# Optimization experiments

Hardware: AMD Instinct MI355X
Metric: run time of the kernel (lower is better)

Reference implementation:

```python
"""Hybrid bidirectional encoder layer (Griffin-style parallel gated branches).

Inputs:
  x   (BATCH, SEQ, D_MODEL) float32 residual stream
  mem (BATCH, N_MEM, D_MODEL) float32 fixed memory tokens
  per-layer parameters stacked over a leading DEPTH axis, plus final norm gain.
Output:
  (BATCH, SEQ, D_MODEL) float32

Per layer:
  h += W_out( sig(g_a) * Up_a(GQA(qk-rmsnorm, 2-D axial rotary)) + sig(g_p) * Up_p(MultiScalePool) )
  h += CrossAttn(rmsnorm(h), rmsnorm(mem))
  h += W2 relu(W1 rmsnorm(h))^2
then a final RMSNorm.
"""
import jax, jax.numpy as jnp
from jax import lax
import numpy as np

D_MODEL = 1024
BATCH = 16
SEQ = 2048
DEPTH = 1

N_MEM = 256
GRID_W = 64
HEAD_DIM = 64
N_Q_HEADS = D_MODEL // 128
N_KV_HEADS = N_Q_HEADS // 4
Q_PER_KV = N_Q_HEADS // N_KV_HEADS
ATTN_WIDTH = N_Q_HEADS * HEAD_DIM
KV_WIDTH = N_KV_HEADS * HEAD_DIM
POOL_WINDOWS = (2, 4, 8, 16)
N_POOL_GROUPS = len(POOL_WINDOWS)
POOL_WIDTH = D_MODEL // 2
POOL_GROUP = POOL_WIDTH // N_POOL_GROUPS
N_BRANCHES = 2
IN_WIDTH = ATTN_WIDTH + 2 * KV_WIDTH + POOL_WIDTH + N_BRANCHES * D_MODEL
Q_BLOCK = 128
ROPE_THETA = 10000.0
ROPE_AXIS_DIM = HEAD_DIM // 2
ROPE_FREQS = ROPE_AXIS_DIM // 2
N_X_HEADS = 4
X_HEAD_DIM = D_MODEL // N_X_HEADS
D_FF = 4 * D_MODEL
EPS = 1e-6


def rmsnorm(x, g):
    xf = x.astype(jnp.float32)
    y = xf * lax.rsqrt(jnp.mean(xf * xf, axis=-1, keepdims=True) + EPS)
    return (y * g.astype(jnp.float32)).astype(x.dtype)


def axial_rope_tables(seq_len):
    rows = seq_len // GRID_W
    row = jnp.repeat(jnp.arange(rows), GRID_W)
    col = jnp.tile(jnp.arange(GRID_W), rows)
    inv = ROPE_THETA ** (-jnp.arange(0, ROPE_AXIS_DIM, 2, dtype=jnp.float32) / ROPE_AXIS_DIM)
    ang = jnp.stack([row, col], axis=1).astype(jnp.float32)[:, :, None] * inv
    return jnp.cos(ang)[:, None, :, None, :], jnp.sin(ang)[:, None, :, None, :]


def apply_rope(x, cos, sin):
    b, s, h, _ = x.shape
    xr = x.reshape(b, s, h, 2, 2, ROPE_FREQS).astype(jnp.float32)
    rot = jnp.stack([-xr[..., 1, :], xr[..., 0, :]], axis=-2)
    return (xr * cos + rot * sin).reshape(x.shape).astype(x.dtype)


def gqa_block_attention(q, k, v):
    b, s, kvh, g, hd = q.shape
    nb = s // Q_BLOCK
    qb = q.reshape(b, nb, Q_BLOCK, kvh, g, hd).transpose(1, 0, 2, 3, 4, 5)
    scale = HEAD_DIM ** -0.5

    def one_block(q_blk):
        sc = jnp.einsum('bqkgd,bskd->bkgqs', q_blk, k).astype(jnp.float32) * scale
        p = jax.nn.softmax(sc, axis=-1).astype(v.dtype)
        return jnp.einsum('bkgqs,bskd->bqkgd', p, v)

    o = lax.map(one_block, qb)
    return o.transpose(1, 0, 2, 3, 4, 5).reshape(b, s, kvh * g * hd)


def multiscale_pool(u):
    b, s, ng, c = u.shape
    uf = u.astype(jnp.float32)
    csum = jnp.concatenate([jnp.zeros((b, 1, ng, c), jnp.float32), jnp.cumsum(uf, axis=1)], axis=1)
    t = jnp.arange(s)
    outs = []
    for gi, w in enumerate(POOL_WINDOWS):
        lo = jnp.clip(t - w // 2, 0, s)
        hi = jnp.clip(t + (w - w // 2), 0, s)
        win_sum = csum[:, hi, gi] - csum[:, lo, gi]
        cnt = (hi - lo).astype(jnp.float32)[None, :, None]
        outs.append(win_sum / cnt - uf[:, :, gi])
    return jnp.stack(outs, axis=2).astype(u.dtype)


def setup_inputs(seed: int = 0) -> dict:
    key = jax.random.key(seed)
    ks = jax.random.split(key, 24)
    f32 = jnp.float32

    def w(k, shape, fan_in):
        return jax.random.normal(k, shape, f32) * (fan_in ** -0.5)

    def gain(k, shape):
        return 1.0 + 0.02 * jax.random.normal(k, shape, f32)

    L = DEPTH
    return {
        "x": jax.random.normal(ks[0], (BATCH, SEQ, D_MODEL), f32),
        "mem": jax.random.normal(ks[1], (BATCH, N_MEM, D_MODEL), f32),
        "g_mix": gain(ks[2], (L, D_MODEL)),
        "w_in": w(ks[3], (L, D_MODEL, IN_WIDTH), D_MODEL),
        "b_gate": 0.01 * jax.random.normal(ks[4], (L, N_BRANCHES * D_MODEL), f32),
        "g_q": gain(ks[5], (L, HEAD_DIM)),
        "g_k": gain(ks[6], (L, HEAD_DIM)),
        "w_attn_up": w(ks[7], (L, ATTN_WIDTH, D_MODEL), ATTN_WIDTH),
        "pool_w": w(ks[8], (L, N_POOL_GROUPS, POOL_GROUP, POOL_GROUP), POOL_GROUP),
        "pool_scale": gain(ks[9], (L, POOL_WIDTH)),
        "w_pool_up": w(ks[10], (L, POOL_WIDTH, D_MODEL), POOL_WIDTH),
        "w_out": w(ks[11], (L, D_MODEL, D_MODEL), D_MODEL),
        "g_cross": gain(ks[12], (L, D_MODEL)),
        "g_mem": gain(ks[13], (L, D_MODEL)),
        "w_xq": w(ks[14], (L, D_MODEL, D_MODEL), D_MODEL),
        "w_xkv": w(ks[15], (L, D_MODEL, 2 * D_MODEL), D_MODEL),
        "w_xo": w(ks[16], (L, D_MODEL, D_MODEL), D_MODEL),
        "g_ffn": gain(ks[17], (L, D_MODEL)),
        "w_ff1": w(ks[18], (L, D_MODEL, D_FF), D_MODEL),
        "w_ff2": w(ks[19], (L, D_FF, D_MODEL), D_FF),
        "g_final": gain(ks[20], (D_MODEL,)),
    }


def reference(x, mem, g_mix, w_in, b_gate, g_q, g_k, w_attn_up, pool_w, pool_scale, w_pool_up,
              w_out, g_cross, g_mem, w_xq, w_xkv, w_xo, g_ffn, w_ff1, w_ff2, g_final):
    b, s, d = x.shape
    m_len = mem.shape[1]
    cos, sin = axial_rope_tables(s)
    h = x
    for l in range(DEPTH):
        n1 = rmsnorm(h, g_mix[l])
        proj = n1 @ w_in[l]
        q, k, v, u, gates = jnp.split(
            proj,
            np.cumsum([ATTN_WIDTH, KV_WIDTH, KV_WIDTH, POOL_WIDTH]).tolist(),
            axis=-1)
        q = rmsnorm(q.reshape(b, s, N_Q_HEADS, HEAD_DIM), g_q[l])
        k = rmsnorm(k.reshape(b, s, N_KV_HEADS, HEAD_DIM), g_k[l])
        q = apply_rope(q, cos, sin).reshape(b, s, N_KV_HEADS, Q_PER_KV, HEAD_DIM)
        k = apply_rope(k, cos, sin)
        v = v.reshape(b, s, N_KV_HEADS, HEAD_DIM)
        a = gqa_block_attention(q, k, v) @ w_attn_up[l]
        pooled = multiscale_pool(u.reshape(b, s, N_POOL_GROUPS, POOL_GROUP))
        pm = jnp.einsum('bsgc,gcd->bsgd', pooled, pool_w[l]).reshape(b, s, POOL_WIDTH)
        p = (pm * pool_scale[l]) @ w_pool_up[l]
        gt = jax.nn.sigmoid(gates + b_gate[l])
        g_a, g_p = jnp.split(gt, 2, axis=-1)
        h = h + (g_a * a + g_p * p) @ w_out[l]

        n2 = rmsnorm(h, g_cross[l])
        mn = rmsnorm(mem, g_mem[l])
        xq = (n2 @ w_xq[l]).reshape(b, s, N_X_HEADS, X_HEAD_DIM)
        xk, xv = jnp.split((mn @ w_xkv[l]).reshape(b, m_len, 2, N_X_HEADS, X_HEAD_DIM), 2, axis=2)
        xk, xv = xk[:, :, 0], xv[:, :, 0]
        sc = jnp.einsum('bshd,bmhd->bhsm', xq, xk).astype(jnp.float32) * (X_HEAD_DIM ** -0.5)
        pr = jax.nn.softmax(sc, axis=-1).astype(xv.dtype)
        xo = jnp.einsum('bhsm,bmhd->bshd', pr, xv).reshape(b, s, d)
        h = h + xo @ w_xo[l]

        n3 = rmsnorm(h, g_ffn[l])
        h = h + jnp.square(jax.nn.relu(n3 @ w_ff1[l])) @ w_ff2[l]
    return rmsnorm(h, g_final)
```

## Files before the change

kernel.hip:

```cpp
#include <hip/hip_runtime.h>
#include <hip/hip_cooperative_groups.h>
#include <hip/hip_bf16.h>
#include <cstdio>
#include <cstdint>
#include <cmath>
namespace cg = cooperative_groups;

#ifndef MK_PER_PHASE
#define MK_PER_PHASE 0
#endif

constexpr int DM = 1024, NB = 16, SEQ = 2048, TOK = NB * SEQ, NMEM = 256, MTOK = NB * NMEM;
constexpr int INW = 3328, DFF = 4096;
constexpr float EPS = 1e-6f;
constexpr float LOG2E = 1.4426950408889634f;
constexpr float QSCALE = 0.125f * LOG2E;
constexpr float XSCALE = 0.0625f * LOG2E;

namespace pg8 {
#define PG8_LAS __attribute__((address_space(3)))
typedef unsigned short bf16_t;
typedef short bf16x8 __attribute__((ext_vector_type(8)));
typedef float f32x4 __attribute__((ext_vector_type(4)));
typedef float f32x2 __attribute__((ext_vector_type(2)));
// ... 15 lines not shown
#define PG8_FENCE() asm volatile("" ::: "memory")

__device__ __forceinline__ void remap_tile(int wgid, int nM, int nN, int& pm, int& pn) {
    const int nwg = nM * nN;
    { const int q = nwg / NXCD, r = nwg % NXCD, xcd = wgid % NXCD, off = wgid / NXCD; wgid = (xcd < r ? xcd * (q + 1) : r * (q + 1) + (xcd - r) * q) + off; }
    const int nig = WGM * nN, gid = wgid / nig, fm = gid * WGM, gsz = (nM - fm) < WGM ? (nM - fm) : WGM;
    pm = fm + ((wgid % nig) % gsz); pn = (wgid % nig) / gsz;
}

struct ProbMN {
    const bf16_t* A; const bf16_t* B; int nM, nN, G, c; int K, lda, ldb, mid; long a_pm, a_pn, b_pb, b_pn;
    __device__ __forceinline__ bool next(int i, Unit& u) const {
        const long L = (long)i * G + c; if (L >= (long)nM * nN) return false;
        remap_tile((int)L, nM, nN, u.pm, u.pn); u.id = 0; return true; }
    __device__ __forceinline__ const char* aptr(const Unit& u) const { return (const char*)(A + (size_t)u.pm * a_pm + (size_t)u.pn * a_pn); }
    __device__ __forceinline__ const char* bptr(const Unit& u) const { return (const char*)(B + (size_t)(u.pm >> 3) * b_pb + (size_t)u.pn * b_pn); }
};
__device__ __forceinline__ ProbMN make_plain(const bf16_t* A, const bf16_t* Bt, int M, int N, int K, int G, int c) {
    ProbMN p; p.A = A; p.B = Bt; p.nM = M / BM; p.nN = N / BM; p.G = G; p.c = c; p.K = K; p.lda = K; p.ldb = K; p.mid = -1;
    p.a_pm = (long)BM * K; p.a_pn = 0; p.b_pb = 0; p.b_pn = (long)BM * K; return p; }

template <long OFF_N1, long OFF_WIN, long OFF_MN, long OFF_WXKV> struct ProbP1 {
    const char* ws; int G, c; int K, lda, ldb, mid;
    static constexpr int NPROJ = 128 * 13, NXK = 64, NXV = 64;
    __device__ __forceinline__ bool next(int i, Unit& u) const {
        const int L = i * G + c; if (L >= NPROJ + NXK + NXV) return false;
        if (L < NPROJ) { remap_tile(L, 128, 13, u.pm, u.pn); u.id = 0; }
        else if (L < NPROJ + NXK) { const int e = L - NPROJ; u.pm = e >> 2; u.pn = e & 3; u.id = 1; }
        else { const int e = L - NPROJ - NXK; u.pm = e >> 4; u.pn = e & 15; u.id = 2; }
        return true; }
    __device__ __forceinline__ const char* aptr(const Unit& u) const {
        const long off = u.id == 0 ? OFF_N1 : (u.id == 1 ? OFF_MN : OFF_WXKV + 1024L * 1024 * 2); return ws + off + (long)u.pm * (256 * 1024 * 2); }
    __device__ __forceinline__ const char* bptr(const Unit& u) const {
        const long off = u.id == 0 ? OFF_WIN : (u.id == 1 ? OFF_WXKV : OFF_MN); return ws + off + (long)u.pn * (256 * 1024 * 2); }
};

typedef f32x4 Acc[2][2][4][2];

__device__ __forceinline__ void store_tile_bf16_np(const Acc& acc, bf16_t* base, int ldc, int wr, int wc, int fr, int fq) {
#pragma unroll
    for (int ai = 0; ai < 2; ++ai)
#pragma unroll
        for (int m = 0; m < 4; ++m) { bf16_t* rowp = base + (size_t)(ai * HALF + wr * 64 + m * 16 + fr) * ldc + wc * 32 + 4 * fq;
#pragma unroll
            for (int bj = 0; bj < 2; ++bj)
#pragma unroll
                for (int n = 0; n < 2; ++n) { const f32x4 v = acc[ai][bj][m][n]; u32x2 w; w.x = pk_bf16(v[0], v[1]); w.y = pk_bf16(v[2], v[3]); *(u32x2*)(rowp + bj * HALF + n * 16) = w; } }
}

struct EpiP1 {
    static constexpr bool PERM = false, AFTER_DRAIN = false, HAS_MID = false;
    bf16_t *Q, *Kb, *Vb, *U, *Gt, *XK, *XVT; const float *bgate, *gq, *gk, *rope;
    __device__ __forceinline__ void mid(Acc&, const Unit&, int, int, int, int) const {}
    __device__ __forceinline__ void qk_rope(Acc& acc, const Unit& u, int wr, int wc, int fr, int fq, PG8_LAS float* xch, int wid, int bj, const float* gain, float oscale, bf16_t* out, int ldo, int ocol0) const {
#pragma unroll
        for (int ai = 0; ai < 2; ++ai)
#pragma unroll
            for (int m = 0; m < 4; ++m) {
                const f32x4 a = acc[ai][bj][m][0], b = acc[ai][bj][m][1];
                float s = (a[0] * a[0] + a[1] * a[1]) + (a[2] * a[2] + a[3] * a[3]) + (b[0] * b[0] + b[1] * b[1]) + (b[2] * b[2] + b[3] * b[3]);
                s += __shfl_xor(s, 16); s += __shfl_xor(s, 32);
                if (fq == 0) xch[wid * 128 + (ai * 4 + m) * 16 + fr] = s;
            }
        asm volatile("s_waitcnt lgkmcnt(0)" ::: "memory"); __builtin_amdgcn_s_barrier(); PG8_FENCE();
        const int axis = wc & 1;
        const int d0 = axis * 32 + 4 * fq;
        const f32x4 g0 = *(const f32x4*)(gain + d0), g1 = *(const f32x4*)(gain + d0 + 16);
        const int gridrow0 = (u.pm & 7) * 4 + wr;
#pragma unroll
        for (int ai = 0; ai < 2; ++ai)
#pragma unroll
            for (int m = 0; m < 4; ++m) {
                const int xi = (ai * 4 + m) * 16 + fr;
                const float tot = xch[wid * 128 + xi] + xch[(wid ^ 1) * 128 + xi];
                const float rs = __builtin_amdgcn_rsqf(tot * (1.0f / 64.0f) + EPS) ;
// ... 22 lines not shown
                        for (int n = 0; n < 2; ++n) { const f32x4 v = acc[ai][1][m][n]; u32x2 w; w.x = pk_bf16(v[0], v[1]); w.y = pk_bf16(v[2], v[3]); *(u32x2*)(rowp + n * 16) = w; } }
            } else if (u.pn < 5) {
                store_tile_bf16_np(acc, U + (size_t)u.pm * BM * 512 + (u.pn - 3) * 256, 512, wr, wc, fr, fq);
            } else {
                const int gc0 = (u.pn - 5) * 256 + wc * 32 + 4 * fq;
                f32x4 bv[2][2];
#pragma unroll
                for (int bj = 0; bj < 2; ++bj)
#pragma unroll
                    for (int n = 0; n < 2; ++n) bv[bj][n] = *(const f32x4*)(bgate + gc0 + bj * HALF + n * 16);
#pragma unroll
                for (int ai = 0; ai < 2; ++ai)
#pragma unroll
                    for (int m = 0; m < 4; ++m) { bf16_t* rowp = Gt + (size_t)(u.pm * BM + ai * HALF + wr * 64 + m * 16 + fr) * 2048 + gc0;
#pragma unroll
                        for (int bj = 0; bj < 2; ++bj)
#pragma unroll
                            for (int n = 0; n < 2; ++n) { f32x4 z = acc[ai][bj][m][n] + bv[bj][n]; f32x4 s;
#pragma unroll
                                for (int j = 0; j < 4; ++j) { const float zz = fminf(fmaxf(z[j], -30.f), 30.f); s[j] = __builtin_amdgcn_rcpf(1.0f + __builtin_amdgcn_exp2f(-zz * LOG2E)); }
                                u32x2 w; w.x = pk_bf16(s[0], s[1]); w.y = pk_bf16(s[2], s[3]); *(u32x2*)(rowp + bj * HALF + n * 16) = w; }
                        PG8_FENCE(); }
            }
        } else if (u.id == 1) {
            store_tile_bf16_np(acc, XK + (size_t)u.pm * BM * 1024 + u.pn * 256, 1024, wr, wc, fr, fq);
        } else {
            store_tile_bf16_np(acc, XVT + (size_t)u.pm * BM * 4096 + u.pn * 256, 4096, wr, wc, fr, fq);
        }
    }
};

struct EpiMix {
    static constexpr bool PERM = true, AFTER_DRAIN = false, HAS_MID = true;
    const bf16_t* Gt; bf16_t* MIX;
    __device__ __forceinline__ void mid(Acc& acc, const Unit& u, int wr, int wc, int fr, int fq) const { PG8_OPAQUE(fr);
#pragma unroll
        for (int ai = 0; ai < 2; ++ai) {
            u32x4 ga[4][2], gp[4][2];
#pragma unroll
            for (int m = 0; m < 4; ++m) { const bf16_t* grow = Gt + (size_t)(u.pm * BM + ai * HALF + wr * 64 + m * 16 + fr) * 2048 + u.pn * 256 + wc * 32 + 8 * fq;
#pragma unroll
                for (int bj = 0; bj < 2; ++bj) { ga[m][bj] = *(const u32x4*)(grow + bj * HALF); gp[m][bj] = *(const u32x4*)(grow + 1024 + bj * HALF); } }
#pragma unroll
            for (int m = 0; m < 4; ++m)
#pragma unroll
                for (int bj = 0; bj < 2; ++bj) { const u32x4 a = ga[m][bj], p = gp[m][bj];
                    f32x4 r0, r1;
                    r0[0] = bf_lo(a.x) * __builtin_amdgcn_rcpf(bf_lo(p.x)); r0[1] = bf_hi(a.x) * __builtin_amdgcn_rcpf(bf_hi(p.x));
                    r0[2] = bf_lo(a.y) * __builtin_amdgcn_rcpf(bf_lo(p.y)); r0[3] = bf_hi(a.y) * __builtin_amdgcn_rcpf(bf_hi(p.y));
                    r1[0] = bf_lo(a.z) * __builtin_amdgcn_rcpf(bf_lo(p.z)); r1[1] = bf_hi(a.z) * __builtin_amdgcn_rcpf(bf_hi(p.z));
// ... 65 lines not shown
            for (int m = 0; m < 4; ++m) p4[ai][m] = *(const f32x4*)(SS + (size_t)(u.pm * BM + ai * HALF + wr * 64 + m * 16 + fr) * 16 + 4 * fq);
#pragma unroll
        for (int ai = 0; ai < 2; ++ai)
#pragma unroll
            for (int m = 0; m < 4; ++m) { const f32x4 q = p4[ai][m]; float s = (q[0] + q[1]) + (q[2] + q[3]); s += __shfl_xor(s, 16); s += __shfl_xor(s, 32);
                rsv[ai][m] = __builtin_amdgcn_rsqf(s * (1.0f / 1024.0f) + EPS) * scale; }
#pragma unroll
        for (int ai = 0; ai < 2; ++ai)
#pragma unroll
            for (int m = 0; m < 4; ++m) { const float rs = rsv[ai][m];
                bf16_t* rowp = O + (size_t)(u.pm * BM + ai * HALF + wr * 64 + m * 16 + fr) * ldc + u.pn * 256 + wc * 32 + 8 * fq;
#pragma unroll
                for (int bj = 0; bj < 2; ++bj) { f32x4 a = acc[ai][bj][m][0] * rs, b = acc[ai][bj][m][1] * rs;
                    if (ACT == 1) {
#pragma unroll
                        for (int j = 0; j < 4; ++j) { const float x = fmaxf(a[j], 0.f), y = fmaxf(b[j], 0.f); a[j] = x * x; b[j] = y * y; } }
                    u32x4 w; w.x = pk_bf16(a[0], a[1]); w.y = pk_bf16(a[2], a[3]); w.z = pk_bf16(b[0], b[1]); w.w = pk_bf16(b[2], b[3]);
                    *(u32x4*)(rowp + bj * HALF) = w; } }
    }
};

struct EpiPlain {
    static constexpr bool PERM = true, AFTER_DRAIN = false, HAS_MID = false;
    bf16_t* O; int ldc;
    __device__ __forceinline__ void mid(Acc&, const Unit&, int, int, int, int) const {}
    __device__ __forceinline__ void operator()(Acc& acc, const Unit& u, int wr, int wc, int fr, int fq, PG8_LAS float*, int) const { PG8_OPAQUE(fr);
#pragma unroll
        for (int ai = 0; ai < 2; ++ai)
#pragma unroll
            for (int m = 0; m < 4; ++m) { bf16_t* rowp = O + (size_t)(u.pm * BM + ai * HALF + wr * 64 + m * 16 + fr) * ldc + u.pn * 256 + wc * 32 + 8 * fq;
#pragma unroll
                for (int bj = 0; bj < 2; ++bj) { const f32x4 a = acc[ai][bj][m][0], b = acc[ai][bj][m][1];
                    u32x4 w; w.x = pk_bf16(a[0], a[1]); w.y = pk_bf16(a[2], a[3]); w.z = pk_bf16(b[0], b[1]); w.w = pk_bf16(b[2], b[3]);
                    *(u32x4*)(rowp + bj * HALF) = w; } }
    }
};

struct EpiSoftmax {
    static constexpr bool PERM = true, AFTER_DRAIN = false, HAS_MID = false;
    bf16_t* P;
    __device__ __forceinline__ void mid(Acc&, const Unit&, int, int, int, int) const {}
    __device__ __forceinline__ void operator()(Acc& acc, const Unit& u, int wr, int wc, int fr, int fq, PG8_LAS float* xch, int) const { PG8_OPAQUE(fr);
        PG8_LAS float* xmax = xch; PG8_LAS float* xsum = xch + 1024;
#pragma unroll
        for (int ai = 0; ai < 2; ++ai)
#pragma unroll
            for (int m = 0; m < 4; ++m) { float mx = -INFINITY;
#pragma unroll
                for (int bj = 0; bj < 2; ++bj)
#pragma unroll
                    for (int n = 0; n < 2; ++n) { const f32x4 v = acc[ai][bj][m][n]; mx = fmaxf(mx, fmaxf(fmaxf(v[0], v[1]), fmaxf(v[2], v[3]))); }
                mx = fmaxf(mx, __shfl_xor(mx, 16)); mx = fmaxf(mx, __shfl_xor(mx, 32));
                if (fq == 0) xmax[(ai * HALF + wr * 64 + m * 16 + fr) * 4 + wc] = mx; }
        asm volatile("s_waitcnt lgkmcnt(0)" ::: "memory"); __builtin_amdgcn_s_barrier(); PG8_FENCE();
#pragma unroll
        for (int ai = 0; ai < 2; ++ai)
#pragma unroll
            for (int m = 0; m < 4; ++m) { const int rl = ai * HALF + wr * 64 + m * 16 + fr; const f32x4 m4 = *(const PG8_LAS f32x4*)(xmax + rl * 4);
                const float mx = fmaxf(fmaxf(m4[0], m4[1]), fmaxf(m4[2], m4[3])); float s = 0.f;
#pragma unroll
                for (int bj = 0; bj < 2; ++bj)
#pragma unroll
                    for (int n = 0; n < 2; ++n) { f32x4 v = acc[ai][bj][m][n];
#pragma unroll
                        for (int j = 0; j < 4; ++j) { v[j] = __builtin_amdgcn_exp2f(v[j] - mx); s += v[j]; }
                        acc[ai][bj][m][n] = v; }
// ... 339 lines not shown
    asm volatile("s_waitcnt lgkmcnt(0)":::"memory");
    #pragma unroll
    for(int i=0;i<4;++i){const int row=i*8+(lane>>3),ch=lane&7; const u32x4 v=*(const u32x4*)(stg+row*64+ch*8); ATTN_STORE16(Ow+(long)row*OP+ch*8,v);} }
  asm volatile("s_waitcnt lgkmcnt(0)\n\ts_barrier":::"memory");
  #undef DMA_K
  #undef DMA_V
  #undef CMASK
  #undef START
  #undef RESC
  #undef ROT
}
constexpr int ATTN_LDS_BYTES=LDS_BYTES;
template<int THRL=8> __device__ __forceinline__ void attn_phase(char*lds,const bf16*Q,const bf16*K,const bf16*V,bf16*O,int vcu,int G){
  for(int u=vcu;u<BATCH*NHEAD*(SEQ/QB);u+=G){ const int grp=u>>5, r=u&31; const int b=grp>>1, kvh=grp&1, hq=r>>3, qb=r&7; attn_unit<THRL>(b,kvh*4+hq,qb,Q,K,V,O,lds); }
}
#undef SBAR
#undef WAIT_BAR
}

constexpr size_t MiB = 1u << 20;
constexpr size_t WS_CTL = 0, CTL_ZERO_BYTES = 16384;
constexpr size_t WS_ROPE = 1 * MiB, WS_SS = 2 * MiB;
constexpr size_t WS_WIN = 4 * MiB, WS_WXKV = 11 * MiB, WS_WCAT = 15 * MiB, WS_WOUT = 17 * MiB, WS_WXQ = 19 * MiB, WS_WXO = 21 * MiB, WS_WFF1 = 23 * MiB, WS_WFF2 = 31 * MiB;
constexpr size_t WS_MN = 40 * MiB, WS_XK = 48 * MiB, WS_XVT = 56 * MiB, WS_HB = 64 * MiB;
constexpr size_t WS_R1 = 128 * MiB;
constexpr size_t WS_R2 = 192 * MiB;
constexpr size_t WS_R3 = 256 * MiB;
constexpr size_t WS_G = 320 * MiB;
constexpr size_t WS_F = 128 * MiB;
constexpr size_t WS_END = 448 * MiB;

constexpr int NWAVES = 8;
constexpr int RING_BYTES = 131072, XCH_OFF = RING_BYTES, MISC_OFF = XCH_OFF + 8192, LDS_BYTES = 147456;
#define GAS __attribute__((address_space(1)))
#define LAS __attribute__((address_space(3)))
typedef unsigned short bf16;
typedef unsigned v4u __attribute__((ext_vector_type(4)));
typedef float f32x4 __attribute__((ext_vector_type(4)));

__device__ __forceinline__ unsigned f2bf(float f) { unsigned u = __builtin_bit_cast(unsigned, f); return (u + 0x7fffu + ((u >> 16) & 1u)) >> 16; }
__device__ __forceinline__ unsigned pk2(float lo, float hi) { return f2bf(lo) | (f2bf(hi) << 16); }
__device__ __forceinline__ float wave_sum(float v) {
#pragma unroll
    for (int o = 1; o < 64; o <<= 1) v += __shfl_xor(v, o);
    return v;
}
#define LDS_WAIT() asm volatile("s_waitcnt lgkmcnt(0)" ::: "memory")
// ... 98 lines not shown
        if (old + 1u == (gen + 1u) * nloc) {
            __builtin_amdgcn_fence(__ATOMIC_RELEASE, "agent");
            asm volatile("s_waitcnt vmcnt(0)" ::: "memory");
            const unsigned og = xb_add(&bar[XB_TOP], 1u);
            const unsigned tg = og / nx;
            if (og + 1u == (tg + 1u) * nx) xb_add(&bar[XB_TOPGEN], 1u);
            else XB_SPIN(xb_ld(&bar[XB_TOPGEN]) == tg, bar);
            __builtin_amdgcn_fence(__ATOMIC_ACQUIRE, "agent");
            xb_add(&bar[XB_XGEN(b.x)], 1u);
            asm volatile("s_waitcnt vmcnt(0)" ::: "memory");
        } else {
            XB_SPIN(xb_ld(&bar[XB_XGEN(b.x)]) == gen, bar);
            __builtin_amdgcn_fence(__ATOMIC_ACQUIRE, "agent");
            asm volatile("s_waitcnt vmcnt(0)" ::: "memory");
        }
    }
    __syncthreads();
}

struct Args {
    const float* in[21]; float* out; unsigned char* ws; int ph_lo, ph_hi;
};
enum { I_X = 0, I_MEM, I_GMIX, I_WIN, I_BGATE, I_GQ, I_GK, I_WATTN, I_POOLW, I_PSCALE, I_WPOOL, I_WOUT, I_GCROSS, I_GMEM, I_WXQ, I_WXKV, I_WXO, I_GFFN, I_WFF1, I_WFF2, I_GFINAL };
constexpr int N_PHASES = 12;

__global__ void __launch_bounds__(NWAVES * 64, 2) mega_fwd(Args args) {
    extern __shared__ __attribute__((aligned(16))) unsigned char lds[];
    LAS unsigned char* ldsp = (LAS unsigned char*)lds;
    LAS float* xch = (LAS float*)(ldsp + XCH_OFF);
    const int tid = threadIdx.x, lane = tid & 63, wave = __builtin_amdgcn_readfirstlane(tid >> 6);
    const int G = gridDim.x; const int bx = blockIdx.x;
    const int vcu = (G % 8 == 0) ? (bx % 8) * (G / 8) + bx / 8 : bx;
    unsigned char* ws = args.ws;
    const int lo = args.ph_lo, hi = args.ph_hi;
    bf16* Win_t = (bf16*)(ws + WS_WIN); bf16* Wxkv_t = (bf16*)(ws + WS_WXKV); bf16* Wcat_t = (bf16*)(ws + WS_WCAT); bf16* Wout_t = (bf16*)(ws + WS_WOUT);
    bf16* Wxq_t = (bf16*)(ws + WS_WXQ); bf16* Wxo_t = (bf16*)(ws + WS_WXO); bf16* Wff1_t = (bf16*)(ws + WS_WFF1); bf16* Wff2_t = (bf16*)(ws + WS_WFF2);
    float* ROPE = (float*)(ws + WS_ROPE); float* SS = (float*)(ws + WS_SS);
    bf16* MNb = (bf16*)(ws + WS_MN); bf16* XK = (bf16*)(ws + WS_XK); bf16* XVT = (bf16*)(ws + WS_XVT); bf16* HB = (bf16*)(ws + WS_HB);
    bf16* N1 = (bf16*)(ws + WS_R1); bf16* AP = (bf16*)(ws + WS_R1); bf16* Pm = (bf16*)(ws + WS_R1);
    bf16* Qb = (bf16*)(ws + WS_R2); bf16* Kb = (bf16*)(ws + WS_R2 + 32 * MiB); bf16* Vb = (bf16*)(ws + WS_R2 + 40 * MiB); bf16* MIX = (bf16*)(ws + WS_R2); bf16* XO = (bf16*)(ws + WS_R2);
    bf16* Ub = (bf16*)(ws + WS_R3); bf16* XQ = (bf16*)(ws + WS_R3);
    bf16* Gt = (bf16*)(ws + WS_G); bf16* Fb = (bf16*)(ws + WS_F);
    float* OUT = args.out;

    volatile LAS unsigned* MISC = (volatile LAS unsigned*)(ldsp + MISC_OFF);
    if (tid < 32) MISC[tid] = 0u;
    __syncthreads();
    XcdBarrier bar; bar.bar = (unsigned*)(ws + WS_CTL); bar.x = 0; bar.st = nullptr;
    if (!MK_PER_PHASE) bar = xcd_barrier_post((unsigned*)(ws + WS_CTL), MISC + 8);
    if (hi > 1000) cg::this_grid().sync();
#ifndef PHASE_MASK
#define PHASE_MASK 0xFFF
#endif
#define IN(k) (((PHASE_MASK >> (k)) & 1) && lo <= (k) && (k) < hi)
#ifndef REPEAT_MASK
#define REPEAT_MASK 0
#endif
#ifndef EXTRA_SYNCS
#define EXTRA_SYNCS 0
#endif
#define PHASE(k) if (IN(k)) _Pragma("unroll") for (int rep_ = 0; rep_ <= ((REPEAT_MASK >> (k)) & 1); ++rep_)
#define REP_SYNC() do { if (rep_) xcd_barrier(bar); } while (0)
#define LOCAL_SEAM(k) do { if (IN(k) && IN((k) + 1)) { asm volatile("s_waitcnt vmcnt(0)" ::: "memory"); __syncthreads(); __builtin_amdgcn_fence(__ATOMIC_ACQUIRE, "agent"); asm volatile("s_waitcnt vmcnt(0)" ::: "memory"); __syncthreads(); } } while (0)
#define SEAM(k) do { if (IN(k) && IN((k) + 1)) { xcd_barrier(bar); } } while (0)
    const int gw = vcu * NWAVES + wave, NGW = G * NWAVES;

    PHASE(0) { REP_SYNC();
        {
            LAS float* T = (LAS float*)ldsp;
            constexpr int B0 = 16 * 13, B1 = 16 * 8, B2 = 8 * 4, B3 = 16 * 4, B4 = 16 * 4, B5 = 16 * 4, B6 = 16 * 16, B7 = 64 * 4;
            constexpr int NBLK = B0 + B1 + B2 + B3 + B4 + B5 + B6 + B7;
            for (int bi = vcu; bi < NBLK; bi += G) {
                int r = bi;
                if (r < B0) { p0_transpose_block(args.in[I_WIN], INW, Win_t, 1024, T, (r / 13) * 64, (r % 13) * 256, tid, nullptr); continue; } r -= B0;
                if (r < B1) { p0_transpose_block(args.in[I_WXKV], 2048, Wxkv_t, 1024, T, (r >> 3) * 64, (r & 7) * 256, tid, nullptr); continue; } r -= B1;
                if (r < B2) { p0_transpose_block(args.in[I_WATTN], 1024, Wcat_t, 1024, T, (r >> 2) * 64, (r & 3) * 256, tid, nullptr); continue; } r -= B2;
                if (r < B3) { p0_transpose_block(args.in[I_WOUT], 1024, Wout_t, 1024, T, (r >> 2) * 64, (r & 3) * 256, tid, nullptr); continue; } r -= B3;
                if (r < B4) { p0_transpose_block(args.in[I_WXQ], 1024, Wxq_t, 1024, T, (r >> 2) * 64, (r & 3) * 256, tid, args.in[I_GCROSS]); continue; } r -= B4;
                if (r < B5) { p0_transpose_block(args.in[I_WXO], 1024, Wxo_t, 1024, T, (r >> 2) * 64, (r & 3) * 256, tid, nullptr); continue; } r -= B5;
                if (r < B6) { p0_transpose_block(args.in[I_WFF1], 4096, Wff1_t, 1024, T, (r >> 4) * 64, (r & 15) * 256, tid, args.in[I_GFFN]); continue; } r -= B6;
                p0_transpose_block(args.in[I_WFF2], 1024, Wff2_t, 4096, T, (r >> 2) * 64, (r & 3) * 256, tid, nullptr);
            }
        }
        for (int r = gw; r < 2048; r += NGW) {
                const int g = r >> 9, cb = (r >> 4) & 31, nb = r & 15, n = nb * 64 + lane, c0 = cb * 4;
                const float* pw = args.in[I_POOLW] + (size_t)g * 128 * 128 + (size_t)c0 * 128; const float* ps = args.in[I_PSCALE] + g * 128; const float* wp = args.in[I_WPOOL] + (size_t)g * 128 * 1024 + n;
                float a[4];
#pragma unroll
                for (int cc = 0; cc < 4; ++cc) a[cc] = 0.f;
                for (int d0 = 0; d0 < 128; d0 += 32) { float w[32];
#pragma unroll
                    for (int dd = 0; dd < 32; ++dd) w[dd] = wp[(size_t)(d0 + dd) * 1024];
#pragma unroll
                    for (int dd = 0; dd < 32; ++dd) { const float ws_ = w[dd] * ps[d0 + dd];
#pragma unroll
                        for (int cc = 0; cc < 4; ++cc) a[cc] += pw[cc * 128 + d0 + dd] * ws_; } }
                *(unsigned long long*)(Wcat_t + (size_t)n * 1024 + 512 + g * 128 + c0) = (unsigned long long)pk2(a[0], a[1]) | ((unsigned long long)pk2(a[2], a[3]) << 32);
        }
        {
            const int gt = vcu * NWAVES * 64 + tid;
            if (gt < 1024) { const int pos = gt >> 4, f = gt & 15; const float inv = exp2f(-(float)f * (13.287712379549449f / 16.0f));
                const float ang = (float)pos * inv; float rev = ang * 0.15915494309189535f; rev -= floorf(rev);
                ROPE[gt] = __builtin_amdgcn_cosf(rev); ROPE[1024 + gt] = __builtin_amdgcn_sinf(rev); }
        }
        for (int m4 = gw; m4 < (TOK + MTOK) / 4; m4 += NGW) { const int m = m4 * 4;
            if (m < TOK) rms_rows_to_bf16<4>(args.in[I_X] + (size_t)m * DM, args.in[I_GMIX], N1 + (size_t)m * DM, lane);
            else rms_rows_to_bf16<4>(args.in[I_MEM] + (size_t)(m - TOK) * DM, args.in[I_GMEM], MNb + (size_t)(m - TOK) * DM, lane);
        }
    }
    SEAM(0);

    PHASE(1) { REP_SYNC();
        typedef pg8::ProbP1<(long)WS_R1, (long)WS_WIN, (long)WS_MN, (long)WS_WXKV> P1; P1 S; S.ws = (const char*)ws; S.G = G; S.c = bx; S.K = 1024; S.lda = 1024; S.ldb = 1024; S.mid = -1;
        pg8::EpiP1 E{Qb, Kb, Vb, Ub, Gt, XK, XVT, args.in[I_BGATE], args.in[I_GQ], args.in[I_GK], ROPE};
        pg8::gemm_phase<pg8::EpiP1, P1, true, true>(ldsp, xch, S, E);
    }
    SEAM(1);

    PHASE(2) { REP_SYNC();
        attn_body::attn_phase((char*)lds, (const attn_body::bf16*)Qb, (const attn_body::bf16*)Kb, (const attn_body::bf16*)Vb, (attn_body::bf16*)AP, vcu, G);
        const int grp = lane >> 4, hw = 1 << grp;
        for (int ch = gw; ch < TOK / 16; ch += NGW) {
            const int t0 = ch * 16, s0 = t0 & (SEQ - 1);
            const bf16* ub = Ub + (size_t)(t0 - s0) * 512 + lane * 8;
            float a[8];
#pragma unroll
            for (int j = 0; j < 8; ++j) a[j] = 0.f;
#pragma unroll
            for (int k = 0; k < 16; ++k) { const int r = s0 - hw + k;
                if (k < 2 * hw && r >= 0 && r < SEQ) { const v4u w = *(const v4u*)(ub + (size_t)r * 512);
                    a[0] += pg8::bf_lo(w.x); a[1] += pg8::bf_hi(w.x); a[2] += pg8::bf_lo(w.y); a[3] += pg8::bf_hi(w.y); a[4] += pg8::bf_lo(w.z); a[5] += pg8::bf_hi(w.z); a[6] += pg8::bf_lo(w.w); a[7] += pg8::bf_hi(w.w); } }
#pragma unroll 4
            for (int i = 0; i < 16; ++i) { const int s = s0 + i; const int lo_s = max(s - hw, 0), hi_s = min(s + hw, SEQ);
                const v4u w = *(const v4u*)(ub + (size_t)s * 512); const float ic = 1.0f / (float)(hi_s - lo_s);
                v4u o; o.x = pk2(a[0] * ic - pg8::bf_lo(w.x), a[1] * ic - pg8::bf_hi(w.x)); o.y = pk2(a[2] * ic - pg8::bf_lo(w.y), a[3] * ic - pg8::bf_hi(w.y));
                o.z = pk2(a[4] * ic - pg8::bf_lo(w.z), a[5] * ic - pg8::bf_hi(w.z)); o.w = pk2(a[6] * ic - pg8::bf_lo(w.w), a[7] * ic - pg8::bf_hi(w.w));
                *(v4u*)(AP + (size_t)(t0 + i) * 1024 + 512 + lane * 8) = o;
                if (s + hw < SEQ) { const v4u p = *(const v4u*)(ub + (size_t)(s + hw) * 512);
                    a[0] += pg8::bf_lo(p.x); a[1] += pg8::bf_hi(p.x); a[2] += pg8::bf_lo(p.y); a[3] += pg8::bf_hi(p.y); a[4] += pg8::bf_lo(p.z); a[5] += pg8::bf_hi(p.z); a[6] += pg8::bf_lo(p.w); a[7] += pg8::bf_hi(p.w); }
                if (s - hw >= 0) { const v4u q = *(const v4u*)(ub + (size_t)(s - hw) * 512);
                    a[0] -= pg8::bf_lo(q.x); a[1] -= pg8::bf_hi(q.x); a[2] -= pg8::bf_lo(q.y); a[3] -= pg8::bf_hi(q.y); a[4] -= pg8::bf_lo(q.z); a[5] -= pg8::bf_hi(q.z); a[6] -= pg8::bf_lo(q.w); a[7] -= pg8::bf_hi(q.w); }
            }
        }
    }
    SEAM(2);

    PHASE(3) { REP_SYNC();
        pg8::ProbMN S = pg8::make_plain(AP, Wcat_t, TOK, 1024, 1024, G, bx); S.mid = 8;
        pg8::EpiMix E{Gt, MIX};
        pg8::gemm_phase<pg8::EpiMix, pg8::ProbMN, true, true>(ldsp, xch, S, E);
    }
    SEAM(3);

    PHASE(4) { REP_SYNC();
        pg8::ProbMN S = pg8::make_plain(MIX, Wout_t, TOK, 1024, 1024, G, bx);
        pg8::EpiRes<0> E{args.in[I_X], HB, SS};
        pg8::gemm_phase<pg8::EpiRes<0>, pg8::ProbMN, true, true>(ldsp, xch, S, E);
    }
    SEAM(4);

    PHASE(5) { REP_SYNC();
        pg8::ProbMN S = pg8::make_plain(HB, Wxq_t, TOK, 1024, 1024, G, bx);
        pg8::EpiRowScale<0> E{SS, XQ, 1024, XSCALE};
        pg8::gemm_phase<pg8::EpiRowScale<0>, pg8::ProbMN, true, true>(ldsp, xch, S, E);
    }
    SEAM(5);

    PHASE(6) { REP_SYNC();
        pg8::ProbMN S; S.A = XQ; S.B = XK; S.nM = TOK / 256; S.nN = 4; S.G = G; S.c = bx; S.K = 256; S.lda = 1024; S.ldb = 1024; S.mid = -1;
        S.a_pm = 256L * 1024; S.a_pn = 256; S.b_pb = 256L * 1024; S.b_pn = 256;
        pg8::EpiSoftmax E{Pm};
        pg8::gemm_phase<pg8::EpiSoftmax, pg8::ProbMN, true, true>(ldsp, xch, S, E);
    }
    SEAM(6);

    PHASE(7) { REP_SYNC();
        pg8::ProbMN S; S.A = Pm; S.B = XVT; S.nM = TOK / 256; S.nN = 4; S.G = G; S.c = bx; S.K = 256; S.lda = 1024; S.ldb = 4096; S.mid = -1;
        S.a_pm = 256L * 1024; S.a_pn = 256; S.b_pb = 256; S.b_pn = 256L * 4096;
        pg8::EpiPlain E{XO, 1024};
        pg8::gemm_phase<pg8::EpiPlain, pg8::ProbMN, true, true>(ldsp, xch, S, E);
    }
    SEAM(7);

    PHASE(8) { REP_SYNC();
        pg8::ProbMN S = pg8::make_plain(XO, Wxo_t, TOK, 1024, 1024, G, bx);
        pg8::EpiRes<1> E{nullptr, HB, SS};
        pg8::gemm_phase<pg8::EpiRes<1>, pg8::ProbMN, true, true>(ldsp, xch, S, E);
    }
    SEAM(8);

    PHASE(9) { REP_SYNC();
        pg8::ProbMN S = pg8::make_plain(HB, Wff1_t, TOK, 4096, 1024, G, bx);
        pg8::EpiRowScale<1> E{SS, Fb, 4096, 1.0f};
        pg8::gemm_phase<pg8::EpiRowScale<1>, pg8::ProbMN, true, true>(ldsp, xch, S, E);
    }
    SEAM(9);

    PHASE(10) { REP_SYNC();
        pg8::ProbMN S = pg8::make_plain(Fb, Wff2_t, TOK, 1024, 4096, G, bx);
        pg8::EpiRes<1> E{nullptr, HB, SS};
        pg8::gemm_phase<pg8::EpiRes<1>, pg8::ProbMN, true, true>(ldsp, xch, S, E);
    }
    SEAM(10);

    PHASE(11) { REP_SYNC();
        const f32x4* gf = (const f32x4*)args.in[I_GFINAL];
        const f32x4 g0 = gf[2 * lane], g1 = gf[2 * lane + 1], g2 = gf[128 + 2 * lane], g3 = gf[128 + 2 * lane + 1];
        for (int m4 = gw; m4 < TOK / 4; m4 += NGW) { const int m = m4 * 4;
            v4u w0[4], w1[4]; float sp[4];
#pragma unroll
            for (int r = 0; r < 4; ++r) { const bf16* hr = HB + (size_t)(m + r) * DM + lane * 8; w0[r] = *(const v4u*)hr; w1[r] = *(const v4u*)(hr + 512); sp[r] = (lane < 16) ? SS[(size_t)(m + r) * 16 + lane] : 0.f; }
#pragma unroll
            for (int r = 0; r < 4; ++r) { const float rs = 1.0f / sqrtf(wave_sum(sp[r]) * (1.f / 1024.f) + EPS);
                f32x4* orow = (f32x4*)(OUT + (size_t)(m + r) * DM) + 2 * lane;
                orow[0] = (f32x4){pg8::bf_lo(w0[r].x), pg8::bf_hi(w0[r].x), pg8::bf_lo(w0[r].y), pg8::bf_hi(w0[r].y)} * rs * g0;
                orow[1] = (f32x4){pg8::bf_lo(w0[r].z), pg8::bf_hi(w0[r].z), pg8::bf_lo(w0[r].w), pg8::bf_hi(w0[r].w)} * rs * g1;
                orow[128] = (f32x4){pg8::bf_lo(w1[r].x), pg8::bf_hi(w1[r].x), pg8::bf_lo(w1[r].y), pg8::bf_hi(w1[r].y)} * rs * g2;
                orow[129] = (f32x4){pg8::bf_lo(w1[r].z), pg8::bf_hi(w1[r].z), pg8::bf_lo(w1[r].w), pg8::bf_hi(w1[r].w)} * rs * g3; }
        }
    }
    for (int e_ = 0; e_ < EXTRA_SYNCS; ++e_) xcd_barrier(bar);
#undef IN
#undef SEAM
#undef LOCAL_SEAM
}

extern "C" void kernel_launch(void* const* d_in, const int* in_sizes, int n_in, void* d_out, int out_size, void* d_ws, size_t ws_size, hipStream_t stream) {
    static int grid = 0;
// ... 25 lines not shown
```

Baseline: 1.449 ms.

## Fold cross-attention Q and output projections into per-batch memory products

Per batch, the memory keys are pre-multiplied by the gain-scaled query weight (KW) and the memory values by the output weight (VW); these products are computed alongside the mix phase. The token-side query projection and the output projection are then absorbed: scores come from one GEMM of the residual against KW, and the residual update comes from one GEMM of probabilities against VW. This removes two token-sized GEMM phases and their grid syncs, and the RMS row scale moves into the softmax epilogue. The trade-off is K=1024 GEMMs per head block, extra workspace for the precomputed products, and an extra bf16 rounding of the combined weights.

```diff
diff --git a/kernel.hip b/kernel.hip
--- a/kernel.hip
+++ b/kernel.hip
@@ -61,17 +61,26 @@
 
 template <long OFF_N1, long OFF_WIN, long OFF_MN, long OFF_WXKV> struct ProbP1 {
     const char* ws; int G, c; int K, lda, ldb, mid;
-    static constexpr int NPROJ = 128 * 13, NXK = 64, NXV = 64;
+    static constexpr int NPROJ = 128 * 13, NXKV = 128;
     __device__ __forceinline__ bool next(int i, Unit& u) const {
-        const int L = i * G + c; if (L >= NPROJ + NXK + NXV) return false;
+        const int L = i * G + c; if (L >= NPROJ + NXKV) return false;
         if (L < NPROJ) { remap_tile(L, 128, 13, u.pm, u.pn); u.id = 0; }
-        else if (L < NPROJ + NXK) { const int e = L - NPROJ; u.pm = e >> 2; u.pn = e & 3; u.id = 1; }
-        else { const int e = L - NPROJ - NXK; u.pm = e >> 4; u.pn = e & 15; u.id = 2; }
+        else { const int e = L - NPROJ; u.pm = e >> 3; u.pn = e & 7; u.id = 1; }
         return true; }
-    __device__ __forceinline__ const char* aptr(const Unit& u) const {
-        const long off = u.id == 0 ? OFF_N1 : (u.id == 1 ? OFF_MN : OFF_WXKV + 1024L * 1024 * 2); return ws + off + (long)u.pm * (256 * 1024 * 2); }
-    __device__ __forceinline__ const char* bptr(const Unit& u) const {
-        const long off = u.id == 0 ? OFF_WIN : (u.id == 1 ? OFF_WXKV : OFF_MN); return ws + off + (long)u.pn * (256 * 1024 * 2); }
+    __device__ __forceinline__ const char* aptr(const Unit& u) const { const long off = u.id == 0 ? OFF_N1 : OFF_MN; return ws + off + (long)u.pm * (256 * 1024 * 2); }
+    __device__ __forceinline__ const char* bptr(const Unit& u) const { const long off = u.id == 0 ? OFF_WIN : OFF_WXKV; return ws + off + (long)u.pn * (256 * 1024 * 2); }
+};
+struct ProbKW {
+    const bf16_t* XKV; const bf16_t* WqB; int G, c; int K, lda, ldb, mid;
+    __device__ __forceinline__ bool next(int i, Unit& u) const { const int L = i * G + c; if (L >= 256) return false; u.pm = L >> 4; u.pn = L & 15; u.id = 0; return true; }
+    __device__ __forceinline__ const char* aptr(const Unit& u) const { return (const char*)(XKV + (size_t)u.pm * 256 * 2048 + (u.pn >> 2) * 256); }
+    __device__ __forceinline__ const char* bptr(const Unit& u) const { return (const char*)(WqB + (size_t)(u.pn & 3) * 256 * 1024 + (u.pn >> 2) * 256); }
+};
+struct ProbVW {
+    const bf16_t* Wxo_t; const bf16_t* XKV; int G, c; int K, lda, ldb, mid;
+    __device__ __forceinline__ bool next(int i, Unit& u) const { const int L = i * G + c; if (L >= 256) return false; u.pm = L >> 6; u.pn = L & 63; u.id = 0; return true; }
+    __device__ __forceinline__ const char* aptr(const Unit& u) const { return (const char*)(Wxo_t + (size_t)u.pm * 256 * 1024 + (u.pn & 3) * 256); }
+    __device__ __forceinline__ const char* bptr(const Unit& u) const { return (const char*)(XKV + (size_t)(u.pn >> 2) * 256 * 2048 + 1024 + (u.pn & 3) * 256); }
 };
 
 typedef f32x4 Acc[2][2][4][2];
@@ -89,7 +98,7 @@
 
 struct EpiP1 {
     static constexpr bool PERM = false, AFTER_DRAIN = false, HAS_MID = false;
-    bf16_t *Q, *Kb, *Vb, *U, *Gt, *XK, *XVT; const float *bgate, *gq, *gk, *rope;
+    bf16_t *Q, *Kb, *Vb, *U, *Gt, *XKV; const float *bgate, *gq, *gk, *rope;
     __device__ __forceinline__ void mid(Acc&, const Unit&, int, int, int, int) const {}
     __device__ __forceinline__ void qk_rope(Acc& acc, const Unit& u, int wr, int wc, int fr, int fq, PG8_LAS float* xch, int wid, int bj, const float* gain, float oscale, bf16_t* out, int ldo, int ocol0) const {
 #pragma unroll
@@ -158,10 +167,8 @@
                                 u32x2 w; w.x = pk_bf16(s[0], s[1]); w.y = pk_bf16(s[2], s[3]); *(u32x2*)(rowp + bj * HALF + n * 16) = w; }
                         PG8_FENCE(); }
             }
-        } else if (u.id == 1) {
-            store_tile_bf16_np(acc, XK + (size_t)u.pm * BM * 1024 + u.pn * 256, 1024, wr, wc, fr, fq);
         } else {
-            store_tile_bf16_np(acc, XVT + (size_t)u.pm * BM * 4096 + u.pn * 256, 4096, wr, wc, fr, fq);
+            store_tile_bf16_np(acc, XKV + (size_t)u.pm * BM * 2048 + u.pn * 256, 2048, wr, wc, fr, fq);
         }
     }
 };
@@ -273,13 +280,13 @@
 
 struct EpiPlain {
     static constexpr bool PERM = true, AFTER_DRAIN = false, HAS_MID = false;
-    bf16_t* O; int ldc;
+    bf16_t* O; int ldc; long o_pm;
     __device__ __forceinline__ void mid(Acc&, const Unit&, int, int, int, int) const {}
     __device__ __forceinline__ void operator()(Acc& acc, const Unit& u, int wr, int wc, int fr, int fq, PG8_LAS float*, int) const { PG8_OPAQUE(fr);
 #pragma unroll
         for (int ai = 0; ai < 2; ++ai)
 #pragma unroll
-            for (int m = 0; m < 4; ++m) { bf16_t* rowp = O + (size_t)(u.pm * BM + ai * HALF + wr * 64 + m * 16 + fr) * ldc + u.pn * 256 + wc * 32 + 8 * fq;
+            for (int m = 0; m < 4; ++m) { bf16_t* rowp = O + (size_t)u.pm * o_pm + (size_t)(ai * HALF + wr * 64 + m * 16 + fr) * ldc + u.pn * 256 + wc * 32 + 8 * fq;
 #pragma unroll
                 for (int bj = 0; bj < 2; ++bj) { const f32x4 a = acc[ai][bj][m][0], b = acc[ai][bj][m][1];
                     u32x4 w; w.x = pk_bf16(a[0], a[1]); w.y = pk_bf16(a[2], a[3]); w.z = pk_bf16(b[0], b[1]); w.w = pk_bf16(b[2], b[3]);
@@ -289,10 +296,24 @@
 
 struct EpiSoftmax {
     static constexpr bool PERM = true, AFTER_DRAIN = false, HAS_MID = false;
-    bf16_t* P;
+    bf16_t* P; const float* SS; float scale;
     __device__ __forceinline__ void mid(Acc&, const Unit&, int, int, int, int) const {}
     __device__ __forceinline__ void operator()(Acc& acc, const Unit& u, int wr, int wc, int fr, int fq, PG8_LAS float* xch, int) const { PG8_OPAQUE(fr);
         PG8_LAS float* xmax = xch; PG8_LAS float* xsum = xch + 1024;
+        {
+            f32x4 p4[2][4];
+#pragma unroll
+            for (int ai = 0; ai < 2; ++ai)
+#pragma unroll
+                for (int m = 0; m < 4; ++m) p4[ai][m] = *(const f32x4*)(SS + (size_t)(u.pm * BM + ai * HALF + wr * 64 + m * 16 + fr) * 16 + 4 * fq);
+#pragma unroll
+            for (int ai = 0; ai < 2; ++ai)
+#pragma unroll
+                for (int m = 0; m < 4; ++m) { const f32x4 q = p4[ai][m]; float s = (q[0] + q[1]) + (q[2] + q[3]); s += __shfl_xor(s, 16); s += __shfl_xor(s, 32);
+                    const float rs = __builtin_amdgcn_rsqf(s * (1.0f / 1024.0f) + EPS) * scale;
+#pragma unroll
+                    for (int bj = 0; bj < 2; ++bj) { acc[ai][bj][m][0] *= rs; acc[ai][bj][m][1] *= rs; } }
+        }
 #pragma unroll
         for (int ai = 0; ai < 2; ++ai)
 #pragma unroll
@@ -678,7 +699,7 @@
 constexpr size_t WS_CTL = 0, CTL_ZERO_BYTES = 16384;
 constexpr size_t WS_ROPE = 1 * MiB, WS_SS = 2 * MiB;
 constexpr size_t WS_WIN = 4 * MiB, WS_WXKV = 11 * MiB, WS_WCAT = 15 * MiB, WS_WOUT = 17 * MiB, WS_WXQ = 19 * MiB, WS_WXO = 21 * MiB, WS_WFF1 = 23 * MiB, WS_WFF2 = 31 * MiB;
-constexpr size_t WS_MN = 40 * MiB, WS_XK = 48 * MiB, WS_XVT = 56 * MiB, WS_HB = 64 * MiB;
+constexpr size_t WS_MN = 40 * MiB, WS_XKV = 48 * MiB, WS_HB = 64 * MiB;
 constexpr size_t WS_R1 = 128 * MiB;
 constexpr size_t WS_R2 = 192 * MiB;
 constexpr size_t WS_R3 = 256 * MiB;
@@ -823,7 +844,7 @@
     const float* in[21]; float* out; unsigned char* ws; int ph_lo, ph_hi;
 };
 enum { I_X = 0, I_MEM, I_GMIX, I_WIN, I_BGATE, I_GQ, I_GK, I_WATTN, I_POOLW, I_PSCALE, I_WPOOL, I_WOUT, I_GCROSS, I_GMEM, I_WXQ, I_WXKV, I_WXO, I_GFFN, I_WFF1, I_WFF2, I_GFINAL };
-constexpr int N_PHASES = 12;
+constexpr int N_PHASES = 10;
 
 __global__ void __launch_bounds__(NWAVES * 64, 2) mega_fwd(Args args) {
     extern __shared__ __attribute__((aligned(16))) unsigned char lds[];
@@ -835,12 +856,12 @@
     unsigned char* ws = args.ws;
     const int lo = args.ph_lo, hi = args.ph_hi;
     bf16* Win_t = (bf16*)(ws + WS_WIN); bf16* Wxkv_t = (bf16*)(ws + WS_WXKV); bf16* Wcat_t = (bf16*)(ws + WS_WCAT); bf16* Wout_t = (bf16*)(ws + WS_WOUT);
-    bf16* Wxq_t = (bf16*)(ws + WS_WXQ); bf16* Wxo_t = (bf16*)(ws + WS_WXO); bf16* Wff1_t = (bf16*)(ws + WS_WFF1); bf16* Wff2_t = (bf16*)(ws + WS_WFF2);
+    bf16* WqB = (bf16*)(ws + WS_WXQ); bf16* Wxo_t = (bf16*)(ws + WS_WXO); bf16* Wff1_t = (bf16*)(ws + WS_WFF1); bf16* Wff2_t = (bf16*)(ws + WS_WFF2);
     float* ROPE = (float*)(ws + WS_ROPE); float* SS = (float*)(ws + WS_SS);
-    bf16* MNb = (bf16*)(ws + WS_MN); bf16* XK = (bf16*)(ws + WS_XK); bf16* XVT = (bf16*)(ws + WS_XVT); bf16* HB = (bf16*)(ws + WS_HB);
+    bf16* MNb = (bf16*)(ws + WS_MN); bf16* XKV = (bf16*)(ws + WS_XKV); bf16* HB = (bf16*)(ws + WS_HB);
     bf16* N1 = (bf16*)(ws + WS_R1); bf16* AP = (bf16*)(ws + WS_R1); bf16* Pm = (bf16*)(ws + WS_R1);
-    bf16* Qb = (bf16*)(ws + WS_R2); bf16* Kb = (bf16*)(ws + WS_R2 + 32 * MiB); bf16* Vb = (bf16*)(ws + WS_R2 + 40 * MiB); bf16* MIX = (bf16*)(ws + WS_R2); bf16* XO = (bf16*)(ws + WS_R2);
-    bf16* Ub = (bf16*)(ws + WS_R3); bf16* XQ = (bf16*)(ws + WS_R3);
+    bf16* Qb = (bf16*)(ws + WS_R2); bf16* Kb = (bf16*)(ws + WS_R2 + 32 * MiB); bf16* Vb = (bf16*)(ws + WS_R2 + 40 * MiB); bf16* MIX = (bf16*)(ws + WS_R2);
+    bf16* Ub = (bf16*)(ws + WS_R3); bf16* KWt = (bf16*)(ws + WS_R3); bf16* VWt = (bf16*)(ws + WS_R3 + 32 * MiB);
     bf16* Gt = (bf16*)(ws + WS_G); bf16* Fb = (bf16*)(ws + WS_F);
     float* OUT = args.out;
 
@@ -869,19 +890,23 @@
     PHASE(0) { REP_SYNC();
         {
             LAS float* T = (LAS float*)ldsp;
-            constexpr int B0 = 16 * 13, B1 = 16 * 8, B2 = 8 * 4, B3 = 16 * 4, B4 = 16 * 4, B5 = 16 * 4, B6 = 16 * 16, B7 = 64 * 4;
-            constexpr int NBLK = B0 + B1 + B2 + B3 + B4 + B5 + B6 + B7;
+            constexpr int B0 = 16 * 13, B1 = 16 * 8, B2 = 8 * 4, B3 = 16 * 4, B5 = 16 * 4, B6 = 16 * 16, B7 = 64 * 4;
+            constexpr int NBLK = B0 + B1 + B2 + B3 + B5 + B6 + B7;
             for (int bi = vcu; bi < NBLK; bi += G) {
                 int r = bi;
                 if (r < B0) { p0_transpose_block(args.in[I_WIN], INW, Win_t, 1024, T, (r / 13) * 64, (r % 13) * 256, tid, nullptr); continue; } r -= B0;
                 if (r < B1) { p0_transpose_block(args.in[I_WXKV], 2048, Wxkv_t, 1024, T, (r >> 3) * 64, (r & 7) * 256, tid, nullptr); continue; } r -= B1;
                 if (r < B2) { p0_transpose_block(args.in[I_WATTN], 1024, Wcat_t, 1024, T, (r >> 2) * 64, (r & 3) * 256, tid, nullptr); continue; } r -= B2;
                 if (r < B3) { p0_transpose_block(args.in[I_WOUT], 1024, Wout_t, 1024, T, (r >> 2) * 64, (r & 3) * 256, tid, nullptr); continue; } r -= B3;
-                if (r < B4) { p0_transpose_block(args.in[I_WXQ], 1024, Wxq_t, 1024, T, (r >> 2) * 64, (r & 3) * 256, tid, args.in[I_GCROSS]); continue; } r -= B4;
                 if (r < B5) { p0_transpose_block(args.in[I_WXO], 1024, Wxo_t, 1024, T, (r >> 2) * 64, (r & 3) * 256, tid, nullptr); continue; } r -= B5;
                 if (r < B6) { p0_transpose_block(args.in[I_WFF1], 4096, Wff1_t, 1024, T, (r >> 4) * 64, (r & 15) * 256, tid, args.in[I_GFFN]); continue; } r -= B6;
                 p0_transpose_block(args.in[I_WFF2], 1024, Wff2_t, 4096, T, (r >> 2) * 64, (r & 3) * 256, tid, nullptr);
             }
+        }
+        for (int r = gw; r < 1024; r += NGW) {
+            const float gsc = args.in[I_GCROSS][r]; const f32x4* xr = (const f32x4*)(args.in[I_WXQ] + (size_t)r * 1024) + lane; unsigned long long* o8 = (unsigned long long*)(WqB + (size_t)r * 1024) + lane;
+#pragma unroll
+            for (int j = 0; j < 4; ++j) { const f32x4 v = xr[64 * j] * gsc; o8[64 * j] = (unsigned long long)pk2(v.x, v.y) | ((unsigned long long)pk2(v.z, v.w) << 32); }
         }
         for (int r = gw; r < 2048; r += NGW) {
                 const int g = r >> 9, cb = (r >> 4) & 31, nb = r & 15, n = nb * 64 + lane, c0 = cb * 4;
@@ -913,7 +938,7 @@
 
     PHASE(1) { REP_SYNC();
         typedef pg8::ProbP1<(long)WS_R1, (long)WS_WIN, (long)WS_MN, (long)WS_WXKV> P1; P1 S; S.ws = (const char*)ws; S.G = G; S.c = bx; S.K = 1024; S.lda = 1024; S.ldb = 1024; S.mid = -1;
-        pg8::EpiP1 E{Qb, Kb, Vb, Ub, Gt, XK, XVT, args.in[I_BGATE], args.in[I_GQ], args.in[I_GK], ROPE};
+        pg8::EpiP1 E{Qb, Kb, Vb, Ub, Gt, XKV, args.in[I_BGATE], args.in[I_GQ], args.in[I_GK], ROPE};
         pg8::gemm_phase<pg8::EpiP1, P1, true, true>(ldsp, xch, S, E);
     }
     SEAM(1);
@@ -950,6 +975,14 @@
         pg8::ProbMN S = pg8::make_plain(AP, Wcat_t, TOK, 1024, 1024, G, bx); S.mid = 8;
         pg8::EpiMix E{Gt, MIX};
         pg8::gemm_phase<pg8::EpiMix, pg8::ProbMN, true, true>(ldsp, xch, S, E);
+        {
+            pg8::ProbKW S1; S1.XKV = XKV; S1.WqB = WqB; S1.G = G; S1.c = bx; S1.K = 256; S1.lda = 2048; S1.ldb = 1024; S1.mid = -1;
+            pg8::EpiPlain E1{KWt, 4096, 256L * 4096};
+            pg8::gemm_phase<pg8::EpiPlain, pg8::ProbKW, true, true>(ldsp, xch, S1, E1);
+            pg8::ProbVW S2; S2.Wxo_t = Wxo_t; S2.XKV = XKV; S2.G = G; S2.c = bx; S2.K = 256; S2.lda = 1024; S2.ldb = 2048; S2.mid = -1;
+            pg8::EpiPlain E2{VWt, 16384, 256L * 16384};
+            pg8::gemm_phase<pg8::EpiPlain, pg8::ProbVW, true, true>(ldsp, xch, S2, E2);
+        }
     }
     SEAM(3);
 
@@ -961,50 +994,36 @@
     SEAM(4);
 
     PHASE(5) { REP_SYNC();
-        pg8::ProbMN S = pg8::make_plain(HB, Wxq_t, TOK, 1024, 1024, G, bx);
-        pg8::EpiRowScale<0> E{SS, XQ, 1024, XSCALE};
-        pg8::gemm_phase<pg8::EpiRowScale<0>, pg8::ProbMN, true, true>(ldsp, xch, S, E);
+        pg8::ProbMN S; S.A = HB; S.B = KWt; S.nM = TOK / 256; S.nN = 4; S.G = G; S.c = bx; S.K = 1024; S.lda = 1024; S.ldb = 4096; S.mid = -1;
+        S.a_pm = 256L * 1024; S.a_pn = 0; S.b_pb = 256L * 4096; S.b_pn = 1024;
+        pg8::EpiSoftmax E{Pm, SS, XSCALE};
+        pg8::gemm_phase<pg8::EpiSoftmax, pg8::ProbMN, true, true>(ldsp, xch, S, E);
     }
     SEAM(5);
 
     PHASE(6) { REP_SYNC();
-        pg8::ProbMN S; S.A = XQ; S.B = XK; S.nM = TOK / 256; S.nN = 4; S.G = G; S.c = bx; S.K = 256; S.lda = 1024; S.ldb = 1024; S.mid = -1;
-        S.a_pm = 256L * 1024; S.a_pn = 256; S.b_pb = 256L * 1024; S.b_pn = 256;
-        pg8::EpiSoftmax E{Pm};
-        pg8::gemm_phase<pg8::EpiSoftmax, pg8::ProbMN, true, true>(ldsp, xch, S, E);
-    }
-    SEAM(6);
-
-    PHASE(7) { REP_SYNC();
-        pg8::ProbMN S; S.A = Pm; S.B = XVT; S.nM = TOK / 256; S.nN = 4; S.G = G; S.c = bx; S.K = 256; S.lda = 1024; S.ldb = 4096; S.mid = -1;
-        S.a_pm = 256L * 1024; S.a_pn = 256; S.b_pb = 256; S.b_pn = 256L * 4096;
-        pg8::EpiPlain E{XO, 1024};
-        pg8::gemm_phase<pg8::EpiPlain, pg8::ProbMN, true, true>(ldsp, xch, S, E);
-    }
-    SEAM(7);
-
-    PHASE(8) { REP_SYNC();
-        pg8::ProbMN S = pg8::make_plain(XO, Wxo_t, TOK, 1024, 1024, G, bx);
+        pg8::ProbMN S; S.A = Pm; S.B = VWt; S.nM = TOK / 256; S.nN = 4; S.G = G; S.c = bx; S.K = 1024; S.lda = 1024; S.ldb = 16384; S.mid = -1;
+        S.a_pm = 256L * 1024; S.a_pn = 0; S.b_pb = 1024; S.b_pn = 256L * 16384;
         pg8::EpiRes<1> E{nullptr, HB, SS};
         pg8::gemm_phase<pg8::EpiRes<1>, pg8::ProbMN, true, true>(ldsp, xch, S, E);
     }
-    SEAM(8);
-
-    PHASE(9) { REP_SYNC();
+    SEAM(6);
+
+    PHASE(7) { REP_SYNC();
         pg8::ProbMN S = pg8::make_plain(HB, Wff1_t, TOK, 4096, 1024, G, bx);
         pg8::EpiRowScale<1> E{SS, Fb, 4096, 1.0f};
         pg8::gemm_phase<pg8::EpiRowScale<1>, pg8::ProbMN, true, true>(ldsp, xch, S, E);
     }
-    SEAM(9);
-
-    PHASE(10) { REP_SYNC();
+    SEAM(7);
+
+    PHASE(8) { REP_SYNC();
         pg8::ProbMN S = pg8::make_plain(Fb, Wff2_t, TOK, 1024, 4096, G, bx);
         pg8::EpiRes<1> E{nullptr, HB, SS};
         pg8::gemm_phase<pg8::EpiRes<1>, pg8::ProbMN, true, true>(ldsp, xch, S, E);
     }
-    SEAM(10);
-
-    PHASE(11) { REP_SYNC();
+    SEAM(8);
+
+    PHASE(9) { REP_SYNC();
         const f32x4* gf = (const f32x4*)args.in[I_GFINAL];
         const f32x4 g0 = gf[2 * lane], g1 = gf[2 * lane + 1], g2 = gf[128 + 2 * lane], g3 = gf[128 + 2 * lane + 1];
         for (int m4 = gw; m4 < TOK / 4; m4 += NGW) { const int m = m4 * 4;
```

Result: faster. 1.408 ms (-2.9%).
